# Optimization experiments

Hardware: AMD Instinct MI355X
Metric: run time of the kernel (lower is better)

Reference implementation:

```python
import jax
import jax.numpy as jnp
from jax import lax

D_MODEL = 1024
BATCH = 4
SEQ = 4096
DEPTH = 2

GRID_W = 64
CTX_LEN = 256
Q_BLOCK = 128
ROPE_THETA = 10000.0
NORM_EPS = 1e-6

GQA_HEADS = 8
GQA_KV_HEADS = 2
GQA_GROUP = GQA_HEADS // GQA_KV_HEADS
GQA_HEAD_DIM = 64
GQA_SCALE = GQA_HEAD_DIM ** -0.5

RWKV_HEADS = 8
RWKV_HEAD = 64
RWKV_DIM = RWKV_HEADS * RWKV_HEAD
DECAY_LORA = 64
AAA_LORA = 64
GATE_LORA = 128
LNX_EPS = 64e-5

MLA_HEADS = 8
Q_LORA = 384
KV_LORA = 256
QK_NOPE = 64
QK_ROPE = 32
V_HEAD = 64
MLA_SCALE = (QK_NOPE + QK_ROPE) ** -0.5

N_BRANCH = 3
BRANCH_W = 512
D_FF = 4 * D_MODEL

RWKV_SPLITS = (RWKV_DIM, RWKV_DIM, RWKV_DIM, 2 * DECAY_LORA, 2 * AAA_LORA, GATE_LORA)
RWKV_IN = 3 * RWKV_DIM + 2 * DECAY_LORA + 2 * AAA_LORA + GATE_LORA
SPLIT_SIZES = (GQA_HEADS * GQA_HEAD_DIM, GQA_KV_HEADS * GQA_HEAD_DIM, GQA_KV_HEADS * GQA_HEAD_DIM,
               RWKV_IN, Q_LORA, KV_LORA, QK_ROPE, N_BRANCH * D_MODEL)
N_IN = sum(SPLIT_SIZES)


def split_last(t, sizes):
    out, start = [], 0
    for s in sizes:
        out.append(t[..., start:start + s])
        start += s
    return out


def rms_norm(x, gain, eps=NORM_EPS):
    xf = x.astype(jnp.float32)
    y = xf * lax.rsqrt(jnp.mean(xf * xf, axis=-1, keepdims=True) + eps)
    return (y * gain.astype(jnp.float32)).astype(x.dtype)


def modulate(h, shift, scale):
    return h * (1.0 + scale) + shift


def rope_1d(x, pos):
    n = x.shape[-1] // 2
    inv_freq = ROPE_THETA ** (-jnp.arange(n, dtype=jnp.float32) / n)
    ang = pos.astype(jnp.float32)[:, None] * inv_freq[None, :]
    cos = jnp.cos(ang)[None, :, None, :]
    sin = jnp.sin(ang)[None, :, None, :]
    xf = x.astype(jnp.float32)
    x1, x2 = xf[..., :n], xf[..., n:]
    return jnp.concatenate([x1 * cos - x2 * sin, x1 * sin + x2 * cos], axis=-1).astype(x.dtype)


def axial_rope(x, rows, cols):
    half = x.shape[-1] // 2
    return jnp.concatenate([rope_1d(x[..., :half], rows), rope_1d(x[..., half:], cols)], axis=-1)


def block_attention(q, k, v, scale):
    b, t, hk, g, dq = q.shape
    nb = t // Q_BLOCK
    qb = jnp.moveaxis(q.reshape(b, nb, Q_BLOCK, hk, g, dq), 1, 0)

    def one_block(qi):
        s = jnp.einsum('bqhgd,bkhd->bhgqk', qi, k, preferred_element_type=jnp.float32) * scale
        p = jax.nn.softmax(s, axis=-1).astype(v.dtype)
        return jnp.einsum('bhgqk,bkhe->bqhge', p, v)

    o = lax.map(one_block, qb)
    return jnp.moveaxis(o, 0, 1).reshape(b, t, hk, g, v.shape[-1])


def gqa_branch(p_ctx, p_lat, q_gain, k_gain, pos, ctx_out):
    def heads(t, n):
        return t.reshape(t.shape[0], t.shape[1], n, GQA_HEAD_DIM)

    def keys_values(p, pos_):
        k = rms_norm(heads(p[1], GQA_KV_HEADS), k_gain)
        if pos_ is not None:
            k = axial_rope(k, *pos_)
        return k, heads(p[2], GQA_KV_HEADS)

    def queries(p, pos_):
        q = rms_norm(heads(p[0], GQA_HEADS), q_gain)
        if pos_ is not None:
            q = axial_rope(q, *pos_)
        return q.reshape(q.shape[0], q.shape[1], GQA_KV_HEADS, GQA_GROUP, GQA_HEAD_DIM)

    k_c, v_c = keys_values(p_ctx, None)
    k_l, v_l = keys_values(p_lat, pos)
    b, t = p_lat[0].shape[:2]
    y_lat = block_attention(queries(p_lat, pos), jnp.concatenate([k_c, k_l], axis=1),
                            jnp.concatenate([v_c, v_l], axis=1), GQA_SCALE).reshape(b, t, GQA_HEADS * GQA_HEAD_DIM)
    y_ctx = None
    if ctx_out:
        bc, tc = p_ctx[0].shape[:2]
        y_ctx = block_attention(queries(p_ctx, None), k_c, v_c, GQA_SCALE).reshape(bc, tc, GQA_HEADS * GQA_HEAD_DIM)
    return y_ctx, y_lat


def centred_shift(u, mu):
    zero = jnp.zeros_like(u[:, :1])
    prev = jnp.concatenate([zero, u[:, :-1]], axis=1)
    nxt = jnp.concatenate([u[:, 1:], zero], axis=1)
    return u + mu[0] * (prev - u) + mu[1] * (nxt - u)


def wkv7_scan(state0, r, decay, k, v, a_vec, b_vec, reverse, emit):
    def step(S, inp):
        r_t, w_t, k_t, v_t, a_t, b_t = inp
        sa = jnp.einsum('bhvk,bhk->bhv', S, a_t)
        S = S * w_t[:, :, None, :] + sa[..., None] * b_t[:, :, None, :] + v_t[..., None] * k_t[:, :, None, :]
        y = jnp.einsum('bhvk,bhk->bhv', S, r_t) if emit else None
        return S, y

    xs = tuple(jnp.moveaxis(t, 1, 0) for t in (r, decay, k, v, a_vec, b_vec))
    S, ys = lax.scan(step, state0, xs, reverse=reverse)
    return S, (jnp.moveaxis(ys, 0, 1) if emit else None)


def rwkv7_branch(u_ctx, u_lat, w0, w2, a0, a2, g2, k_k, k_a, r_k, ln_w, ln_b, ctx_out):
    out_dtype = u_lat.dtype
    k_a_h = k_a.reshape(RWKV_HEADS, RWKV_HEAD).astype(jnp.float32)

    def heads(t):
        return t.reshape(t.shape[0], t.shape[1], RWKV_HEADS, RWKV_HEAD)

    def prep(u):
        r, k, v, wd, ad, gd = split_last(u.astype(jnp.float32), RWKV_SPLITS)
        kk = heads(k * k_k)
        kk = kk / jnp.maximum(jnp.sqrt(jnp.sum(kk * kk, axis=-1, keepdims=True)), 1e-12)
        return heads(r), heads(k), heads(v), kk, wd, ad, gd

    def direction_inputs(k, kk, wd, ad, d):
        wd_d = wd[..., d * DECAY_LORA:(d + 1) * DECAY_LORA]
        ad_d = ad[..., d * AAA_LORA:(d + 1) * AAA_LORA]
        w_log = -jax.nn.softplus(-(w0[d] + jnp.tanh(wd_d) @ w2[d])) - 0.5
        decay = heads(jnp.exp(-jnp.exp(w_log)))
        a = heads(jax.nn.sigmoid(a0[d] + ad_d @ a2[d]))
        k_d = k * (1.0 + (a - 1.0) * k_a_h)
        return decay, k_d, -kk, kk * a

    def bonus(r, k_d, v):
        return jnp.sum(r * k_d * r_k, axis=-1, keepdims=True) * v

    def finish(y, bon, gd):
        b, t = y.shape[:2]
        mu = jnp.mean(y, axis=-1, keepdims=True)
        var = jnp.mean(jnp.square(y - mu), axis=-1, keepdims=True)
        yn = ((y - mu) * lax.rsqrt(var + LNX_EPS)).reshape(b, t, RWKV_DIM) * ln_w + ln_b
        out = (yn + bon.reshape(b, t, RWKV_DIM)) * (jax.nn.sigmoid(gd) @ g2)
        return out.astype(out_dtype)

    r_c, k_c, v_c, kk_c, wd_c, ad_c, gd_c = prep(u_ctx)
    r_l, k_l, v_l, kk_l, wd_l, ad_l, gd_l = prep(u_lat)
    state0 = jnp.zeros((u_ctx.shape[0], RWKV_HEADS, RWKV_HEAD, RWKV_HEAD), jnp.float32)
    ys_c, bs_c, ys_l, bs_l = [], [], [], []
    for d in range(2):
        rev = d == 1
        dec_c, kd_c, av_c, bv_c = direction_inputs(k_c, kk_c, wd_c, ad_c, d)
        s_ctx, y_c = wkv7_scan(state0, r_c, dec_c, kd_c, v_c, av_c, bv_c, rev, ctx_out)
        dec_l, kd_l, av_l, bv_l = direction_inputs(k_l, kk_l, wd_l, ad_l, d)
        _, y_l = wkv7_scan(s_ctx, r_l, dec_l, kd_l, v_l, av_l, bv_l, rev, True)
        ys_l.append(y_l)
        bs_l.append(bonus(r_l, kd_l, v_l))
        if ctx_out:
            ys_c.append(y_c)
            bs_c.append(bonus(r_c, kd_c, v_c))
    y_lat = finish(ys_l[0] + ys_l[1], bs_l[0] + bs_l[1], gd_l)
    y_ctx = finish(ys_c[0] + ys_c[1], bs_c[0] + bs_c[1], gd_c) if ctx_out else None
    return y_ctx, y_lat


def mla_branch(p_ctx, p_lat, q_norm, q_up, kv_norm, kv_up, pos, ctx_out):
    def keys_values(p, pos_):
        kv_down, k_rope = p[1], p[2]
        b, t = kv_down.shape[:2]
        kv = (rms_norm(kv_down, kv_norm) @ kv_up).reshape(b, t, MLA_HEADS, QK_NOPE + V_HEAD)
        k_rope = k_rope[:, :, None, :]
        if pos_ is not None:
            k_rope = axial_rope(k_rope, *pos_)
        k = jnp.concatenate([kv[..., :QK_NOPE], jnp.broadcast_to(k_rope, (b, t, MLA_HEADS, QK_ROPE))], axis=-1)
        return k, kv[..., QK_NOPE:]

    def queries(p, pos_):
        q_down = p[0]
        b, t = q_down.shape[:2]
        q = (rms_norm(q_down, q_norm) @ q_up).reshape(b, t, MLA_HEADS, QK_NOPE + QK_ROPE)
        if pos_ is not None:
            q = jnp.concatenate([q[..., :QK_NOPE], axial_rope(q[..., QK_NOPE:], *pos_)], axis=-1)
        return q[:, :, :, None, :]

    k_c, v_c = keys_values(p_ctx, None)
    k_l, v_l = keys_values(p_lat, pos)
    b, t = p_lat[0].shape[:2]
    y_lat = block_attention(queries(p_lat, pos), jnp.concatenate([k_c, k_l], axis=1),
                            jnp.concatenate([v_c, v_l], axis=1), MLA_SCALE).reshape(b, t, MLA_HEADS * V_HEAD)
    y_ctx = None
    if ctx_out:
        bc, tc = p_ctx[0].shape[:2]
        y_ctx = block_attention(queries(p_ctx, None), k_c, v_c, MLA_SCALE).reshape(bc, tc, MLA_HEADS * V_HEAD)
    return y_ctx, y_lat


def merge_branches(ys, gate_logits, w_branch, w_out):
    d = w_out.shape[0]
    gates = jax.nn.sigmoid(gate_logits)
    mixed = gates[..., :d] * (ys[0] @ w_branch[0])
    for i in range(1, N_BRANCH):
        mixed = mixed + gates[..., i * d:(i + 1) * d] * (ys[i] @ w_branch[i])
    return mixed @ w_out


def sqrelu_mlp(h, w1, w2):
    return jnp.square(jax.nn.relu(h @ w1)) @ w2


def setup_inputs(seed: int = 0) -> dict:
    key = jax.random.key(seed)
    keys = iter(jax.random.split(key, 48))
    f32 = jnp.float32
    L, D = DEPTH, D_MODEL

    def normal(shape, scale):
        return jax.random.normal(next(keys), shape, f32) * scale

    def uniform(shape, lo, hi):
        return jax.random.uniform(next(keys), shape, f32, lo, hi)

    return {
        'x': normal((BATCH, SEQ, D), 1.0),
        'c': normal((BATCH, D), 1.0),
        'ctx': normal((BATCH, CTX_LEN, D), 1.0),
        'c_ctx': normal((D,), 1.0),
        'w_mod': normal((L, D, 6 * D), 0.5 * D ** -0.5),
        'b_mod': normal((L, 6 * D), 0.02),
        'g_norm1': 1.0 + normal((L, D), 0.02),
        'g_norm2': 1.0 + normal((L, D), 0.02),
        'w_in': normal((L, D, N_IN), D ** -0.5),
        'gqa_q_gain': 1.0 + normal((L, GQA_HEAD_DIM), 0.02),
        'gqa_k_gain': 1.0 + normal((L, GQA_HEAD_DIM), 0.02),
        'rwkv_shift_mu': uniform((L, 2, RWKV_IN), 0.0, 0.5),
        'rwkv_w0': uniform((L, 2, RWKV_DIM), -6.0, -1.0),
        'rwkv_w2': normal((L, 2, DECAY_LORA, RWKV_DIM), 0.1 * DECAY_LORA ** -0.5),
        'rwkv_a0': normal((L, 2, RWKV_DIM), 0.1),
# ... rest of the reference not shown
```

## Files before the change

kernel.hip:

```cpp
#include <hip/hip_runtime.h>
#include <hip/hip_bf16.h>
#include <cstdio>
#include <cstdint>

#ifndef ONE_LAUNCH
#define ONE_LAUNCH 1
#define P2_WGS 8
#endif

constexpr int DM = 1024, NB = 4, SEQ = 4096, CTX = 256, RPB = SEQ + CTX  , MROWS = NB * RPB  , HM = 2 * RPB  ;
constexpr int NIN = 6432, PPW = 3584  , NGATE = 3072;
constexpr int C_GQ = 0, C_GK = 512, C_GV = 640, C_RW = 768, C_QD = 2688, C_KVD = 3072, C_KR = 3328, C_GATE = 3360;
constexpr int RW_R = 0, RW_K = 512, RW_V = 1024, RW_WD = 1536, RW_AD = 1664, RW_GD = 1792, RWIN = 1920;
constexpr int DFF = 4096;
constexpr float NORM_EPS = 1e-6f, LNX_EPS = 64e-5f;

__device__ __forceinline__ int otid() { int t = threadIdx.x; asm volatile("" : "+v"(t)); return t; }
namespace pg8 {
#define PG8_LAS __attribute__((address_space(3)))
typedef unsigned short bf16_t;
typedef short bf16x8 __attribute__((ext_vector_type(8)));
typedef float f32x4 __attribute__((ext_vector_type(4)));
typedef unsigned u32x4 __attribute__((ext_vector_type(4)));
constexpr int BM = 256, BK = 64, HALF = 128, HTB = HALF * BK * 2, STAGE_BYTES = 8 * HTB, NXCD = 8, WGM = 8;
// ... 5 lines not shown
struct Unit { int pm, pn, ka; };
struct Gemm { const bf16_t* A; const bf16_t* Bt; int lda, ldb, K; };

struct TileOrder {
    int nM, nN, nwg, G, c, skipctx;
    __device__ void init(int nM_, int nN_, int G_, int c_, int skip_) { nM = nM_; nN = nN_; nwg = nM * nN; G = G_; c = c_; skipctx = skip_; }
    __device__ bool next(int i, Unit& u) const {
        const long L = (long)i * G + c; if (L >= nwg) return false;
        int wgid = (int)L; { const int q = nwg / NXCD, r = nwg % NXCD, xcd = wgid % NXCD, off = wgid / NXCD; wgid = (xcd < r ? xcd * (q + 1) : r * (q + 1) + (xcd - r) * q) + off; }
        const int nig = WGM * nN, gid = wgid / nig, fm = gid * WGM, gsz = (nM - fm) < WGM ? (nM - fm) : WGM;
        u.pm = fm + ((wgid % nig) % gsz); u.pn = (wgid % nig) / gsz; u.ka = 0;
        if (skipctx) u.pm = u.pm + u.pm / 16 + 1;
        return true;
    }
    __device__ __forceinline__ void a_ready(const Unit&) const {}
    __device__ __forceinline__ void done(const Unit&) const {}
};

struct CtxSplitOrder {
    int G, c, kslice;
    __device__ void init(int G_, int c_, int kslice_) { G = G_; c = c_; kslice = kslice_; }
    __device__ bool next(int i, Unit& u) const { const int L = i * G + c; if (L >= 64) return false; const int t = L >> 2; u.pm = (t >> 2) * 17; u.pn = t & 3; u.ka = (L & 3) * kslice; return true; }
    __device__ __forceinline__ void a_ready(const Unit&) const {}
    __device__ __forceinline__ void done(const Unit&) const {}
};
__device__ __forceinline__ unsigned cvt_pk_bf16(float lo, float hi) { unsigned r; asm volatile("v_cvt_pk_bf16_f32 %0, %1, %2" : "=v"(r) : "v"(lo), "v"(hi)); return r; }
__device__ __forceinline__ float bf_lo(unsigned w) { return __uint_as_float(w << 16); }
__device__ __forceinline__ float bf_hi(unsigned w) { return __uint_as_float(w & 0xffff0000u); }

enum { EPI_BF16 = 0, EPI_RELU2 = 1, EPI_SIGMOID = 2, EPI_ROWSCALE = 3, EPI_MLAQ = 4, EPI_GATEMUL0 = 5, EPI_GATEMUL = 6, EPI_RESID = 7 };
template <int MODE> struct Epi {
    static constexpr bool PERM = true, AFTER_DRAIN = false;
    bf16_t* O; int ldc;
    const float* rs;
    const bf16_t* G; int ldg;
    const float* tc; const float* ts;
    int first;
    int pm_off, kslice;
    float* part;
    const float* xsl; const float* xsc; float* xdl; float* xdc; const float* gate;
    __device__ __forceinline__ void operator()(const f32x4 (&acc)[2][2][4][2], const Unit& u, int wr, int wc, int fr, int fq) const {
        const int col0 = u.pn * BM + wc * 32 + 8 * fq;
        if constexpr (MODE == EPI_RESID) {
            const int gpm = u.pm + pm_off, b = gpm / 17, t = gpm % 17;
            const float* xs = (t == 0) ? xsc + (size_t)(b * CTX) * DM : xsl + (size_t)(b * SEQ + (t - 1) * 256) * DM;
            float* xd = (t == 0) ? xdc + (size_t)(b * CTX) * DM : xdl + (size_t)(b * SEQ + (t - 1) * 256) * DM;
            const float* gv = gate + (size_t)((t == 0) ? 4 : b) * 6144;
            f32x4 g[2][2];
#pragma unroll
            for (int bj = 0; bj < 2; ++bj)
#pragma unroll
                for (int n = 0; n < 2; ++n) g[bj][n] = *(const f32x4*)(gv + col0 + bj * HALF + 4 * n);
#pragma unroll
            for (int ai = 0; ai < 2; ++ai)
#pragma unroll
                for (int m = 0; m < 4; ++m) { const size_t ro = (size_t)(ai * HALF + wr * 64 + m * 16 + fr) * DM + col0;
#pragma unroll
                    for (int bj = 0; bj < 2; ++bj)
#pragma unroll
                        for (int n = 0; n < 2; ++n) {
                            if (u.ka != 0) *(f32x4*)(part + (size_t)(u.ka / kslice - 1) * 1048576 + (size_t)(b * CTX) * DM + ro + bj * HALF + 4 * n) = g[bj][n] * acc[ai][bj][m][n];
                            else { const f32x4 xv = *(const f32x4*)(xs + ro + bj * HALF + 4 * n);
                                *(f32x4*)(xd + ro + bj * HALF + 4 * n) = xv + g[bj][n] * acc[ai][bj][m][n]; } } }
        } else {
            const int row0 = u.pm * BM + wr * 64 + fr;
#pragma unroll
            for (int ai = 0; ai < 2; ++ai)
#pragma unroll
                for (int m = 0; m < 4; ++m) { const int row = row0 + ai * HALF + m * 16; bf16_t* rowp = O + (size_t)row * ldc + col0;
                    float rsc = 1.f; int pr = 0, pc = 0; bool lat = false;
                    if constexpr (MODE == EPI_ROWSCALE || MODE == EPI_MLAQ) rsc = rs[row];
                    if constexpr (MODE == EPI_MLAQ) { const int s = row % RPB; lat = s >= CTX; const int tt = s - CTX; pr = (tt >> 6) & 63; pc = tt & 63; }
#pragma unroll
                    for (int bj = 0; bj < 2; ++bj) { f32x4 v0 = acc[ai][bj][m][0], v1 = acc[ai][bj][m][1];
                        if constexpr (MODE == EPI_RELU2) {
#pragma unroll
                            for (int e = 0; e < 4; ++e) { float a = fmaxf(v0[e], 0.f), b = fmaxf(v1[e], 0.f); v0[e] = a * a; v1[e] = b * b; } }
                        if constexpr (MODE == EPI_SIGMOID) {
#pragma unroll
                            for (int e = 0; e < 4; ++e) { v0[e] = 1.f / (1.f + __expf(-v0[e])); v1[e] = 1.f / (1.f + __expf(-v1[e])); } }
                        if constexpr (MODE == EPI_ROWSCALE || MODE == EPI_MLAQ) { v0 = v0 * rsc; v1 = v1 * rsc; }
                        if constexpr (MODE == EPI_MLAQ) {
                            const int g32 = u.pn * 8 + bj * 4 + wc;
                            if (g32 % 3 == 2) {
                                f32x4 p0, p1;
#pragma unroll
                                for (int e = 0; e < 4; ++e) { p0[e] = __shfl_xor(v0[e], 16); p1[e] = __shfl_xor(v1[e], 16); }
                                if (lat) { const int pos = (fq < 2) ? pr : pc; const f32x4 c0 = *(const f32x4*)(tc + pos * 8), c1 = *(const f32x4*)(tc + pos * 8 + 4), s0 = *(const f32x4*)(ts + pos * 8), s1 = *(const f32x4*)(ts + pos * 8 + 4);
                                    if ((fq & 1) == 0) { v0 = v0 * c0 - p0 * s0; v1 = v1 * c1 - p1 * s1; } else { v0 = p0 * s0 + v0 * c0; v1 = p1 * s1 + v1 * c1; } }
                            } }
                        if constexpr (MODE == EPI_GATEMUL0 || MODE == EPI_GATEMUL) {
                            const u32x4 gw = *(const u32x4*)(G + (size_t)row * ldg + col0 + bj * HALF);
                            v0[0] *= bf_lo(gw.x); v0[1] *= bf_hi(gw.x); v0[2] *= bf_lo(gw.y); v0[3] *= bf_hi(gw.y); v1[0] *= bf_lo(gw.z); v1[1] *= bf_hi(gw.z); v1[2] *= bf_lo(gw.w); v1[3] *= bf_hi(gw.w);
                            if (MODE == EPI_GATEMUL && !first) { const u32x4 ow = *(const u32x4*)(rowp + bj * HALF);
                                v0[0] += bf_lo(ow.x); v0[1] += bf_hi(ow.x); v0[2] += bf_lo(ow.y); v0[3] += bf_hi(ow.y); v1[0] += bf_lo(ow.z); v1[1] += bf_hi(ow.z); v1[2] += bf_lo(ow.w); v1[3] += bf_hi(ow.w); } }
                        u32x4 w; w.x = cvt_pk_bf16(v0[0], v0[1]); w.y = cvt_pk_bf16(v0[2], v0[3]); w.z = cvt_pk_bf16(v1[0], v1[1]); w.w = cvt_pk_bf16(v1[2], v1[3]);
                        *(u32x4*)(rowp + bj * HALF) = w; } }
        }
    }
};

template <class EpiT, class Sched, bool ALIGN_EPI>
// ... 550 lines not shown
#undef VRD
#undef KRD
#undef ENDW
#undef GAP3
#undef GAP2
#undef GAPB
#undef STEP
}
#undef A9_SBAR
#undef A9_PIN
#undef A9_MFMA
#undef A9_WAIT_BAR
}

constexpr size_t MiB = 1u << 20;
constexpr size_t WS_CTL = 0, CTL_BYTES = 1 * MiB;
constexpr size_t WS_MOD = 1 * MiB;
constexpr size_t WS_T16C = WS_MOD + 256 * 1024, WS_T16S = WS_T16C + 4096, WS_T8C = WS_T16S + 4096, WS_T8S = WS_T8C + 2048;
constexpr size_t WS_RSQ = WS_MOD + 320 * 1024, WS_RSKV = WS_RSQ + 64 * 1024;
constexpr size_t WS_TAB = WS_MOD + 512 * 1024;
constexpr size_t WS_WT = 3 * MiB;
constexpr size_t WT_IN = 0, WT_G = WT_IN + (size_t)PPW * DM * 2, WT_QU = WT_G + (size_t)NGATE * DM * 2, WT_KVU = WT_QU + (size_t)768 * 384 * 2, WT_BR = WT_KVU + (size_t)1024 * 256 * 2,
                 WT_OUT = WT_BR + (size_t)3 * DM * 512 * 2, WT_F1 = WT_OUT + (size_t)DM * DM * 2, WT_F2 = WT_F1 + (size_t)DFF * DM * 2, WT_END = WT_F2 + (size_t)DM * DFF * 2;
static_assert(WT_END <= 36 * MiB, "weights");
constexpr size_t WS_CTXX = WS_WT + 36 * MiB;
constexpr size_t WS_XN = WS_CTXX + 4 * MiB;
constexpr size_t WS_HALF = WS_XN + 34 * MiB;
constexpr int NUNIT = 32 * (RPB / 32);
constexpr size_t H_PP = 0, H_QM = H_PP + (size_t)HM * PPW * 2, H_KVM = H_QM + (size_t)HM * 768 * 2, H_MO = H_KVM + (size_t)HM * 1024 * 2, H_PHI = H_MO + (size_t)HM * 512 * 2,
                 H_PSI = H_PHI + (size_t)NUNIT * 8192, H_GC = H_PSI + (size_t)NUNIT * 8192, H_END = H_GC + (size_t)NUNIT * 256;
constexpr size_t WS_END = WS_HALF + H_END;
static_assert(WS_END + 12 * MiB <= 256 * MiB, "workspace (the 12 MiB after WS_END hold transient scratch: pass-3 parking / split-K slabs)");
constexpr size_t WS_GB = WS_HALF + H_PHI, WS_MIX = WS_GB + (size_t)HM * 3 * DM * 2;
constexpr size_t WS_HID = WS_HALF;
static_assert(WS_MIX + (size_t)HM * DM * 2 <= WS_HALF + H_GC && WS_HID + (size_t)MROWS * DFF * 2 <= WS_END, "overlays");
constexpr int CW_BAR = 4096, CW_ATT = 16384;

#define GAS __attribute__((address_space(1)))
#define LAS __attribute__((address_space(3)))
typedef unsigned short bf16;
typedef unsigned v4u __attribute__((ext_vector_type(4)));
typedef float f32x4 __attribute__((ext_vector_type(4)));
typedef float f32x8 __attribute__((ext_vector_type(8)));
#define LDS_WAIT() asm volatile("s_waitcnt lgkmcnt(0)" ::: "memory")
__device__ __forceinline__ unsigned f2bf(float f) { unsigned u = __builtin_bit_cast(unsigned, f); return (u + 0x7fffu + ((u >> 16) & 1u)) >> 16; }
__device__ __forceinline__ unsigned pk2(float lo, float hi) { return f2bf(lo) | (f2bf(hi) << 16); }
__device__ __forceinline__ float bf2f(unsigned short h) { return __uint_as_float((unsigned)h << 16); }

#define XB_TMO      128
#define XB_XCNT(j)  (256  + 64 * (j))
#define XB_XSUB(j)  (1280 + 64 * (j))
#define XB_XGEN(j)  (2304 + 64 * (j))
#define XB_TOP      3328
#define XB_TOPGEN   3392
#define XCD_BAR_WORDS 3456
#define XB_SPIN_CAP (1u << 22)
__device__ __forceinline__ unsigned xb_ld(unsigned* p)              { return __hip_atomic_load(p, __ATOMIC_RELAXED, __HIP_MEMORY_SCOPE_AGENT); }
__device__ __forceinline__ unsigned xb_add(unsigned* p, unsigned v) { return __hip_atomic_fetch_add(p, v, __ATOMIC_RELAXED, __HIP_MEMORY_SCOPE_AGENT); }
__device__ __forceinline__ unsigned xb_xcc_id() { return (unsigned)__builtin_amdgcn_s_getreg((3 << 11) | 20) & 0xFu; }
#define XB_SPIN(cond, bar) do { unsigned _sp = 0; while (cond) { __builtin_amdgcn_s_sleep(1); \
    if ((++_sp & 255u) == 0u) { if (xb_ld(&(bar)[XB_TMO])) break; if (_sp > XB_SPIN_CAP) { atomicAdd(&(bar)[XB_TMO], 1u); break; } } } } while (0)
struct XcdBarrier { unsigned* bar; unsigned x; volatile LAS unsigned* st; };
__device__ __forceinline__ XcdBarrier xcd_barrier_post(unsigned* bar, volatile LAS unsigned* st) {
    XcdBarrier b; b.bar = bar; b.x = xb_xcc_id(); b.st = st;
    if (threadIdx.x == 0) (void)xb_add(&bar[XB_XCNT(b.x)], 1u);
    return b;
// ... 47 lines not shown
__device__ __forceinline__ const float* inp(int i) { const CAS Args* ap = (const CAS Args*)__builtin_amdgcn_kernarg_segment_ptr(); asm volatile("" : "+s"(ap)); return ap->in[i]; }
struct Frame {
    LAS unsigned char* lds; unsigned char* ldsg;
    unsigned* ctl; unsigned char* ws; float* out;
    int G, bid;
};
#define FTID() otid()
#define FLANE() (otid() & 63)
#define FWAVE() __builtin_amdgcn_readfirstlane(otid() >> 6)
__device__ __forceinline__ float wave_sum(float v) {
#pragma unroll
    for (int o = 1; o < 64; o <<= 1) v += __shfl_xor(v, o);
    return v;
}
__device__ __forceinline__ const float* xrow_ptr(const float* xl, const float* xc, int m) { const int b = m / RPB, s = m % RPB; return (s < CTX) ? xc + (size_t)(b * CTX + s) * DM : xl + (size_t)(b * SEQ + s - CTX) * DM; }

__device__ __forceinline__ void p0_transpose_item(const float* W, int ldw, int col0, int Kd, int N, bf16* WT, const float* kscale, LAS unsigned* scr, int item, int lane, int ldwt) {
    const int nblk = (N + 63) / 64, kb = item / nblk, nb = item % nblk, k0 = 64 * kb, n0 = 64 * nb, c = lane & 15, r4 = lane >> 4;
    const bool valid = n0 + 4 * c < N;
#pragma unroll
    for (int i = 0; i < 8; ++i) { const int k = 8 * i + 2 * r4; f32x4 a = (f32x4){0.f, 0.f, 0.f, 0.f}, bq = a;
        if (valid) { a = *(const f32x4*)(W + (size_t)(k0 + k) * ldw + col0 + n0 + 4 * c); bq = *(const f32x4*)(W + (size_t)(k0 + k + 1) * ldw + col0 + n0 + 4 * c); }
        if (kscale) { a = a * kscale[k0 + k]; bq = bq * kscale[k0 + k + 1]; }
#pragma unroll
        for (int e = 0; e < 4; ++e) scr[(4 * c + e) * 33 + (k >> 1)] = pk2(a[e], bq[e]); }
    LDS_WAIT(); asm volatile("" ::: "memory");
#pragma unroll
    for (int t = 0; t < 8; ++t) { const int n = (lane >> 3) + 8 * t, j = lane & 7; const LAS unsigned* p = scr + n * 33 + 4 * j;
        v4u o; o.x = p[0]; o.y = p[1]; o.z = p[2]; o.w = p[3];
        if (n0 + n < N) *(v4u*)(WT + (size_t)(n0 + n) * ldwt + k0 + 8 * j) = o; }
    LDS_WAIT(); asm volatile("" ::: "memory");
}

constexpr int WI_A = 16 * 53, WI_B = 16 * 48, WI_C2 = 6 * 12, WI_D = 4 * 16, WI_E = 8 * 16, WI_F = 16 * 16, WI_G = 16 * 64, WI_H = 64 * 16;
constexpr int WI_MIX = WI_A + WI_B + WI_C2 + WI_D + 3 * WI_E + WI_F, WI_ALL = WI_MIX + WI_G + WI_H;
__device__ __forceinline__ void weight_items(Frame& F, int l, int it0, int it1, int w, int nw);
__device__ __forceinline__ void ph_weights(Frame& F, int l) {
    unsigned char* wt = F.ws + WS_WT;
    if (l == 0) {
        LAS float* sl = (LAS float*)F.lds;
        LAS float* red = (LAS float*)(F.lds + 32768);
        for (int i = FTID(); i < 5 * 1024; i += 512) { const int j = i >> 10, k = i & 1023; const float c = (j < 4) ? inp(I_C)[j * 1024 + k] : inp(I_CCTX)[k]; sl[i] = c / (1.f + __expf(-c)); }
        __syncthreads();
        for (int it = F.bid; it < 2 * 96; it += F.G) {
            const int ll = it / 96, n0 = (it % 96) * 64;
            const float* wm = inp(I_WMOD) + (size_t)ll * 1024 * 6144 + n0 + FLANE();
            float a0 = 0, a1 = 0, a2 = 0, a3 = 0, a4 = 0;
            for (int k = FWAVE() * 128; k < FWAVE() * 128 + 128; ++k) { const float w = wm[(size_t)k * 6144]; a0 += sl[k] * w; a1 += sl[1024 + k] * w; a2 += sl[2048 + k] * w; a3 += sl[3072 + k] * w; a4 += sl[4096 + k] * w; }
            LAS float* r = red + FWAVE() * 320 + FLANE(); r[0] = a0; r[64] = a1; r[128] = a2; r[192] = a3; r[256] = a4;
            __syncthreads();
            if (FTID() < 320) { float s = 0; for (int w = 0; w < 8; ++w) s += red[w * 320 + FTID()]; const int j = FTID() >> 6, n = n0 + (FTID() & 63);
                ((float*)(F.ws + WS_MOD))[(size_t)(ll * 5 + j) * 6144 + n] = s + inp(I_BMOD)[ll * 6144 + n]; }
            __syncthreads();
        }
        if (F.bid == F.G - 1) {
            for (int i = FTID(); i < 64 * 16; i += 512) { const int pos = i >> 4, f = i & 15; const float ang = (float)pos * powf(10000.f, -(float)f / 16.f); ((float*)(F.ws + WS_T16C))[i] = cosf(ang); ((float*)(F.ws + WS_T16S))[i] = sinf(ang); }
            for (int i = FTID(); i < 64 * 8; i += 512) { const int pos = i >> 3, f = i & 7; const float ang = (float)pos * powf(10000.f, -(float)f / 8.f); ((float*)(F.ws + WS_T8C))[i] = cosf(ang); ((float*)(F.ws + WS_T8S))[i] = sinf(ang); }
        }
        __syncthreads();
    }
    {
        bf16* w2P = (bf16*)(F.ws + WS_TAB); bf16* a2B = (bf16*)(F.ws + WS_TAB + 131072); bf16* g2P = (bf16*)(F.ws + WS_TAB + 524288);
        const float* w2 = inp(I_W2) + (size_t)l * 2 * 64 * 512; const float* a2 = inp(I_A2) + (size_t)l * 2 * 64 * 512; const float* g2 = inp(I_G2R) + (size_t)l * 128 * 512;
        const float* mu = inp(I_MU) + (size_t)l * 2 * RWIN;
        for (int idx = F.bid * 512 + FTID(); idx < 65536; idx += F.G * 512) {
            { const int dh = idx >> 12, d = dh >> 3, hd = dh & 7, rem = idx & 4095, Ii = rem >> 11, J = (rem >> 10) & 1, S = (rem >> 9) & 1, ln = (rem >> 3) & 63, e = rem & 7;
              const int i = 32 * Ii + 16 * S + 8 * (e >> 2) + 4 * (ln >> 5) + (e & 3), k = 32 * J + (ln & 31);
              w2P[idx] = (bf16)f2bf(w2[(size_t)(d * 64 + i) * 512 + hd * 64 + k]); }
            { const int hd = idx >> 13, rem = idx & 8191, Ii = rem >> 11, Iv = (rem >> 10) & 1, S = (rem >> 9) & 1, ln = (rem >> 3) & 63, e = rem & 7;
              const int i = 32 * Ii + 16 * S + 8 * (e >> 2) + 4 * (ln >> 5) + (e & 3), v = 32 * Iv + (ln & 31);
              g2P[idx] = (bf16)f2bf(g2[(size_t)i * 512 + hd * 64 + v]); } }
        {   bf16* DF = (bf16*)(F.ws + WS_TAB + 655360);
            for (int idx = F.bid * 512 + FTID(); idx < 60 * 3 * 2 * 64 * 8; idx += F.G * 512) {
                const int e = idx & 7, ln = (idx >> 3) & 63, q = (idx >> 9) & 1, w = (idx >> 10) % 3, blk = idx / 3072, r = ln & 31, h = ln >> 5, cc = 32 * blk + r;
                const float m0 = mu[cc], m1 = mu[RWIN + cc]; const float cf = (w == 0) ? 1.f - m0 - m1 : (w == 1 ? m0 : m1);
                DF[idx] = (r == 16 * q + 8 * h + e) ? (bf16)f2bf(cf) : (bf16)0; } }
        for (int idx = F.bid * 512 + FTID(); idx < 196608; idx += F.G * 512) {
            const int dh = idx / 12288, rem = idx % 12288, w = rem >> 12, k = (rem >> 6) & 63, i = rem & 63, d = dh >> 3, hd = dh & 7;
            const float m0 = mu[RW_AD + d * 64 + i], m1 = mu[RWIN + RW_AD + d * 64 + i]; const float cf = (w == 0) ? 1.f - m0 - m1 : (w == 1 ? m0 : m1);
            a2B[idx] = (bf16)f2bf(a2[(size_t)(d * 64 + i) * 512 + hd * 64 + k] * cf); } }
    weight_items(F, l, 0, WI_MIX, F.bid * NWAVES + FWAVE(), F.G * NWAVES);
    { v4u* z = (v4u*)((bf16*)(wt + WT_IN) + (size_t)3360 * DM); const int nz = 224 * DM * 2 / 16; unsigned z0; asm volatile("v_mov_b32 %0, 0" : "=v"(z0));
      for (int i = F.bid * 512 + FTID(); i < nz; i += F.G * 512) z[i] = (v4u){z0, z0, z0, z0}; }
}
__device__ __forceinline__ void weight_items(Frame& F, int l, int it0, int it1, int w, int nw) {
    unsigned char* wt = F.ws + WS_WT;
    LAS unsigned* scr = (LAS unsigned*)(F.lds + FWAVE() * 16384);
    const float* win = inp(I_WIN) + (size_t)l * DM * NIN;
    constexpr int I_A = WI_A, I_B = WI_B, I_C2 = WI_C2, I_D = WI_D, I_E = WI_E, I_F = WI_F, I_G = WI_G;
    for (int it = it0 + w; it < it1; it += nw) {
        int r = it; const int lane = FLANE();
        if (r < I_A) { p0_transpose_item(win, NIN, 0, DM, 3360, (bf16*)(wt + WT_IN), nullptr, scr, r, lane, DM); continue; } r -= I_A;
        if (r < I_B) { p0_transpose_item(win, NIN, C_GATE, DM, NGATE, (bf16*)(wt + WT_G), nullptr, scr, r, lane, DM); continue; } r -= I_B;
        if (r < I_C2) { p0_transpose_item(inp(I_QUP) + (size_t)l * 384 * 768, 768, 0, 384, 768, (bf16*)(wt + WT_QU), inp(I_QNORM) + l * 384, scr, r, lane, 384); continue; } r -= I_C2;
        if (r < I_D) { p0_transpose_item(inp(I_KVUP) + (size_t)l * 256 * 1024, 1024, 0, 256, 1024, (bf16*)(wt + WT_KVU), inp(I_KVNORM) + l * 256, scr, r, lane, 256); continue; } r -= I_D;
        if (r < 3 * I_E) { const int i = r / I_E; p0_transpose_item(inp(I_WBR) + (size_t)(l * 3 + i) * 512 * DM, DM, 0, 512, DM, (bf16*)(wt + WT_BR) + (size_t)i * DM * 512, nullptr, scr, r % I_E, lane, 512); continue; } r -= 3 * I_E;
        if (r < I_F) { p0_transpose_item(inp(I_WOUT) + (size_t)l * DM * DM, DM, 0, DM, DM, (bf16*)(wt + WT_OUT), nullptr, scr, r, lane, DM); continue; } r -= I_F;
        if (r < I_G) { p0_transpose_item(inp(I_FF1) + (size_t)l * DM * DFF, DFF, 0, DM, DFF, (bf16*)(wt + WT_F1), nullptr, scr, r, lane, DM); continue; } r -= I_G;
        p0_transpose_item(inp(I_FF2) + (size_t)l * DFF * DM, DM, 0, DFF, DM, (bf16*)(wt + WT_F2), nullptr, scr, r, lane, DFF);
    }
}

__device__ __forceinline__ void ph_norm(Frame& F, int l, const float* xl, const float* xc, const float* g, int which, bool skipctx, const float* part = nullptr) {
    const int gw = F.bid * NWAVES + FWAVE(), NGW = F.G * NWAVES;
    const float* mod = (const float*)(F.ws + WS_MOD) + (size_t)l * 5 * 6144;
    bf16* XN = (bf16*)(F.ws + WS_XN);
    for (int m = gw; m < MROWS; m += NGW) {
        const int b = m / RPB, s = m % RPB; if (skipctx && s < CTX) continue;
        const f32x4* xr = (const f32x4*)xrow_ptr(xl, xc, m) + FLANE();
        const float* mv = mod + (size_t)((s < CTX) ? 4 : b) * 6144 + which * 3072;
        f32x4 v[4]; float ss = 0.f;
#pragma unroll
        for (int j = 0; j < 4; ++j) { v[j] = xr[64 * j];
            if (part && s < CTX) { const f32x4* pr = (const f32x4*)(part + (size_t)(b * CTX + s) * DM) + FLANE() + 64 * j; v[j] = v[j] + pr[0] + pr[262144] + pr[524288]; }
            ss += (v[j].x * v[j].x + v[j].y * v[j].y) + (v[j].z * v[j].z + v[j].w * v[j].w); }
        const float rstd = 1.f / sqrtf(wave_sum(ss) * (1.f / DM) + NORM_EPS);
        unsigned long long* o8 = (unsigned long long*)(XN + (size_t)m * DM) + FLANE();
#pragma unroll
        for (int j = 0; j < 4; ++j) { const int c = 4 * FLANE() + 256 * j; const f32x4 gg = *(const f32x4*)(g + c), sh = *(const f32x4*)(mv + c), sc = *(const f32x4*)(mv + 1024 + c);
            const f32x4 y = v[j] * rstd * gg * (sc + 1.0f) + sh;
            o8[64 * j] = (unsigned long long)pk2(y.x, y.y) | ((unsigned long long)pk2(y.z, y.w) << 32); }
    }
}
__device__ __forceinline__ void ph_final(Frame& F) {
    const int gw = F.bid * NWAVES + FWAVE(), NGW = F.G * NWAVES; const float* g = inp(I_GFIN);
    for (int m = gw; m < NB * SEQ; m += NGW) {
        f32x4* xr = (f32x4*)(F.out + (size_t)m * DM) + FLANE(); f32x4 v[4]; float ss = 0.f;
#pragma unroll
        for (int j = 0; j < 4; ++j) { v[j] = xr[64 * j]; ss += (v[j].x * v[j].x + v[j].y * v[j].y) + (v[j].z * v[j].z + v[j].w * v[j].w); }
        const float rstd = 1.f / sqrtf(wave_sum(ss) * (1.f / DM) + NORM_EPS);
#pragma unroll
        for (int j = 0; j < 4; ++j) { const f32x4 gg = *(const f32x4*)(g + 4 * FLANE() + 256 * j); xr[64 * j] = v[j] * rstd * gg; }
    }
// ... 512 lines not shown
    unsigned* ctr = F.ctl + CW_ATT + ((l * 2 + half) * 2 + rep) * 64;
    LAS unsigned* slot = (LAS unsigned*)(F.lds + MISC_OFF);
    const bf16* PP = (const bf16*)(F.ws + WS_HALF + H_PP); const bf16* QM = (const bf16*)(F.ws + WS_HALF + H_QM); const bf16* KVM = (const bf16*)(F.ws + WS_HALF + H_KVM);
    bf16* MO = (bf16*)(F.ws + WS_HALF + H_MO); bf16* DUM = (bf16*)(F.ws + WS_END);
    const int nunits = ctx_out ? 544 : 512;
    for (;;) {
        if (FTID() == 0) slot[0] = atomicAdd(ctr, 1u);
        __syncthreads();
        const int u = (int)slot[0];
        __syncthreads();
        if (u >= nunits) break;
        int type, bl, h, qb, nkeys, qrow0;
        if (u < 512) { type = u >> 8; const int v = u & 255; bl = v >> 7; h = (v >> 4) & 7; qb = v & 15; nkeys = RPB; qrow0 = bl * RPB + CTX + qb * 256; }
        else { const int v = u - 512; type = v >> 4; bl = (v >> 3) & 1; h = v & 7; qb = 0; nkeys = CTX; qrow0 = bl * RPB; }
        const int krow0 = bl * RPB;
        att::Args a;
        if (type == 0) {
            a.Q = QM + (size_t)qrow0 * 768 + h * 96; a.ldq = 768; a.K0 = KVM + (size_t)krow0 * 1024 + h * 128; a.ldk0 = 1024; a.K1 = PP + (size_t)krow0 * PPW + C_KR; a.ldk1 = PPW;
            a.V = KVM + (size_t)krow0 * 1024 + h * 128 + 64; a.ldv = 1024; a.O = (rep ? DUM : MO) + (size_t)qrow0 * 512 + h * 64; a.ldo = 512; a.nkeys = nkeys;
            a.rope_t0 = (u < 512) ? qb * 256 : -1; a.tc = (const float*)(F.ws + WS_T8C); a.ts = (const float*)(F.ws + WS_T8S);
            at96::Args b; b.Q = a.Q; b.ldq = a.ldq; b.K0 = a.K0; b.ldk0 = a.ldk0; b.K1 = a.K1; b.ldk1 = a.ldk1; b.V = a.V; b.ldv = a.ldv; b.O = a.O; b.ldo = a.ldo; b.nkeys = a.nkeys;
            b.rope_t0 = a.rope_t0; b.tc = a.tc; b.ts = a.ts;
            at96::unit(b, (char*)F.ldsg);
        } else {
            const int kvh = h >> 2;
            a.Q = PP + (size_t)qrow0 * PPW + C_GQ + h * 64; a.ldq = PPW; a.K0 = PP + (size_t)krow0 * PPW + C_GK + kvh * 64; a.ldk0 = PPW; a.K1 = a.K0; a.ldk1 = PPW;
            a.V = PP + (size_t)krow0 * PPW + C_GV + kvh * 64; a.ldv = PPW; a.O = rep ? DUM + (size_t)qrow0 * 512 + h * 64 : (bf16*)PP + (size_t)qrow0 * PPW + C_GQ + h * 64; a.ldo = rep ? 512 : PPW; a.nkeys = nkeys; a.rope_t0 = -1; a.tc = nullptr; a.ts = nullptr;
            at64::Args b; b.Q = a.Q; b.ldq = a.ldq; b.K = a.K0; b.ldk = a.ldk0; b.V = a.V; b.ldv = a.ldv; b.O = a.O; b.ldo = a.ldo; b.nkeys = a.nkeys;
            at64::unit(b, (char*)F.ldsg);
        }
    }
}

enum { OP_W0 = 0, OP_NORM1, OP_INPROJ, OP_PREP, OP_UP, OP_MIXER, OP_FINISH, OP_MERGE, OP_WOUT, OP_NORM2, OP_FFUP, OP_FFDOWN, OP_FINAL };
constexpr int N_PHASES = 36;
__global__ void __launch_bounds__(NWAVES * 64, 2) trunk_fwd(Args args) {
    extern __shared__ __attribute__((aligned(16))) unsigned char lds[];
    Frame F;
    F.lds = (LAS unsigned char*)lds; F.ldsg = lds;
    F.G = gridDim.x; F.bid = blockIdx.x; F.ws = args.ws; F.ctl = (unsigned*)(args.ws + WS_CTL); F.out = args.out;
    volatile LAS unsigned* MISC = (volatile LAS unsigned*)(F.lds + MISC_OFF);
    for (int u = threadIdx.x; u < 32; u += NWAVES * 64) MISC[u] = 0u;
    __syncthreads();
    const int lo = args.ph_lo, hi = args.ph_hi;
    XcdBarrier bar = xcd_barrier_post(F.ctl + CW_BAR, MISC + 8);
#ifdef EXTRA_OP
    for (int pp = 2 * lo; pp < 2 * hi; ++pp) { const int p = pp >> 1, rep = pp & 1;
#else
    for (int p = lo; p < hi; ++p) { const int rep = 0;
#endif
        GAS unsigned char* wsg_ = (GAS unsigned char*)args.ws; GAS float* outg_ = (GAS float*)args.out; int bid_ = blockIdx.x, G_ = gridDim.x;
        asm volatile("" : "+s"(wsg_), "+s"(outg_), "+s"(bid_), "+s"(G_));
        unsigned char* ws = (unsigned char*)wsg_; float* outp = (float*)outg_;
        F.ws = ws; F.out = outp; F.bid = bid_; F.G = G_; F.ctl = (unsigned*)(ws + WS_CTL);
        unsigned char* wt = ws + WS_WT; const bf16* XN = (const bf16*)(ws + WS_XN); float* ctxx = (float*)(ws + WS_CTXX);
        int op, l = 0, half = 0;
        if (p == 0) op = OP_W0; else if (p == N_PHASES - 1) op = OP_FINAL;
        else { const int q = p - 1, r = q % 17; l = q / 17; if (r == 0) op = OP_NORM1; else if (r <= 7) { half = 0; op = OP_INPROJ + (r - 1); } else if (r <= 13) { half = 1; op = OP_PREP + (r - 8); } else op = OP_NORM2 + (r - 14); }
#ifdef ONLY_OP
        op = ONLY_OP;
#endif
#ifdef EXTRA_OP
        if (rep && op != EXTRA_OP) continue;
#endif
        const float* xl = (l == 0) ? inp(I_X) : F.out; const float* xc = (l == 0) ? inp(I_CTX) : ctxx;
        const bool ctx_out = (l == 0);
        const int nMf = ctx_out ? 68 : 64, nMh = ctx_out ? 34 : 32, skipf = ctx_out ? 0 : 1;
        switch (op) {
        case OP_W0: ph_weights(F, 0); break;
        case OP_NORM1: if (l == 1) ph_weights(F, 1); ph_norm(F, l, xl, xc, inp(I_G1) + l * DM, 0, false, (l == 1) ? (const float*)(ws + WS_END) : nullptr); break;
#define RUN_INPROJ(hh) do { pg8::Gemm g_{XN + (size_t)(hh) * HM * DM, (const bf16*)(wt + WT_IN), DM, DM, DM}; pg8::TileOrder S_; S_.init(HM / 256, PPW / 256, F.G, F.bid, 0); \
            pg8::Epi<pg8::EPI_BF16> E_{}; E_.O = (bf16*)(ws + WS_HALF + H_PP); E_.ldc = PPW; pg8::gemm_phase<pg8::Epi<pg8::EPI_BF16>, pg8::TileOrder, true>(F.lds, g_, S_, E_); } while (0)
        case OP_INPROJ: RUN_INPROJ(half); break;
        case OP_PREP: if (rep == 0) ph_prep(F, l, half); ph_rwkv1(F, l); break;
        case OP_UP: {
            { pg8::Gemm g{(const bf16*)(ws + WS_HALF + H_PP) + C_QD, (const bf16*)(wt + WT_QU), PPW, 384, 384}; pg8::TileOrder S; S.init(HM / 256, 3, F.G, F.bid, 0);
              pg8::Epi<pg8::EPI_ROWSCALE> E{}; E.O = (bf16*)(ws + WS_HALF + H_QM); E.ldc = 768; E.rs = (const float*)(ws + WS_RSQ);
              pg8::gemm_phase<pg8::Epi<pg8::EPI_ROWSCALE>, pg8::TileOrder, true>(F.lds, g, S, E); }
            { pg8::Gemm g{(const bf16*)(ws + WS_HALF + H_PP) + C_KVD, (const bf16*)(wt + WT_KVU), PPW, 256, 256}; pg8::TileOrder S; S.init(HM / 256, 4, F.G, (F.bid + 102) % F.G, 0);
              pg8::Epi<pg8::EPI_ROWSCALE> E{}; E.O = (bf16*)(ws + WS_HALF + H_KVM); E.ldc = 1024; E.rs = (const float*)(ws + WS_RSKV);
              pg8::gemm_phase<pg8::Epi<pg8::EPI_ROWSCALE>, pg8::TileOrder, true>(F.lds, g, S, E); } } break;
        case OP_MIXER: ph_mixer(F, l, half, rep); break;
        case OP_FINISH: ph_rwkv3(F, l, ctx_out); break;
        case OP_MERGE: {
            { pg8::Gemm g{XN + (size_t)half * HM * DM, (const bf16*)(wt + WT_G), DM, DM, DM}; pg8::TileOrder S; S.init(nMh, 12, F.G, F.bid, skipf);
              pg8::Epi<pg8::EPI_SIGMOID> E{}; E.O = (bf16*)(ws + WS_GB); E.ldc = 3 * DM;
              pg8::gemm_phase<pg8::Epi<pg8::EPI_SIGMOID>, pg8::TileOrder, true>(F.lds, g, S, E); }
            xcd_barrier(bar);
            if (half == 0 && rep == 0 && F.bid >= nMh * 4) weight_items(F, l, WI_MIX, WI_ALL, (F.bid - nMh * 4) * NWAVES + FWAVE(), (F.G - nMh * 4) * NWAVES);
            for (int i = 0; i < 3; ++i) {
                const bf16* A = (i == 0) ? (const bf16*)(ws + WS_HALF + H_PP) + C_GQ : (i == 1) ? (const bf16*)(ws + WS_HALF + H_PP) + C_QD : (const bf16*)(ws + WS_HALF + H_MO);
                pg8::Gemm g{A, (const bf16*)(wt + WT_BR) + (size_t)i * DM * 512, (i == 2) ? 512 : PPW, 512, 512}; pg8::TileOrder S; S.init(nMh, 4, F.G, F.bid, skipf);
                pg8::Epi<pg8::EPI_GATEMUL> E{}; E.O = (bf16*)(ws + WS_MIX); E.ldc = DM; E.G = (const bf16*)(ws + WS_GB) + i * DM; E.ldg = 3 * DM; E.first = (i == 0);
                pg8::gemm_phase<pg8::Epi<pg8::EPI_GATEMUL>, pg8::TileOrder, true>(F.lds, g, S, E); }
            } break;
        case OP_WOUT: {
            pg8::Gemm g{(const bf16*)(ws + WS_MIX), (const bf16*)(wt + WT_OUT), DM, DM, DM}; pg8::TileOrder S; S.init(nMh, 4, F.G, F.bid, skipf);
            pg8::Epi<pg8::EPI_RESID> E{}; E.xsl = xl; E.xsc = xc; E.xdl = F.out; E.xdc = ctxx; E.gate = (const float*)(ws + WS_MOD) + (size_t)l * 5 * 6144 + 2048; E.pm_off = half * 34; E.part = nullptr; E.kslice = 1;
            pg8::gemm_phase<pg8::Epi<pg8::EPI_RESID>, pg8::TileOrder, true>(F.lds, g, S, E);
            if (half == 0) RUN_INPROJ(1);
            } break;
        case OP_NORM2: ph_norm(F, l, F.out, ctxx, inp(I_G2) + l * DM, 1, !ctx_out); break;
        case OP_FFUP: {
            pg8::Gemm g{XN, (const bf16*)(wt + WT_F1), DM, DM, DM}; pg8::TileOrder S; S.init(nMf, 16, F.G, F.bid, skipf);
            pg8::Epi<pg8::EPI_RELU2> E{}; E.O = (bf16*)(ws + WS_HID); E.ldc = DFF;
            pg8::gemm_phase<pg8::Epi<pg8::EPI_RELU2>, pg8::TileOrder, true>(F.lds, g, S, E); } break;
        case OP_FFDOWN: {
            pg8::Gemm g{(const bf16*)(ws + WS_HID), (const bf16*)(wt + WT_F2), DFF, DFF, DFF}; pg8::TileOrder S; S.init(64, 4, F.G, F.bid, 1);
            pg8::Epi<pg8::EPI_RESID> E{}; E.xsl = F.out; E.xsc = ctxx; E.xdl = F.out; E.xdc = ctxx; E.gate = (const float*)(ws + WS_MOD) + (size_t)l * 5 * 6144 + 5120; E.pm_off = 0; E.part = nullptr; E.kslice = 1;
            pg8::gemm_phase<pg8::Epi<pg8::EPI_RESID>, pg8::TileOrder, true>(F.lds, g, S, E);
            if (ctx_out) { pg8::Gemm g2{(const bf16*)(ws + WS_HID), (const bf16*)(wt + WT_F2), DFF, DFF, DFF / 4}; pg8::CtxSplitOrder S2; S2.init(F.G, F.bid, DFF / 4);
                E.part = (float*)(ws + WS_END); E.kslice = DFF / 4; pg8::gemm_phase<pg8::Epi<pg8::EPI_RESID>, pg8::CtxSplitOrder, true>(F.lds, g2, S2, E); } } break;
        default: ph_final(F); break;
        }
#ifdef EXTRA_OP
        if (pp + 1 < 2 * hi) xcd_barrier(bar);
#else
        if (p + 1 < hi) xcd_barrier(bar);
#endif
    }
}

extern "C" void kernel_launch(void* const* d_in, const int* in_sizes, int n_in, void* d_out, int out_size, void* d_ws, size_t ws_size, hipStream_t stream) {
    static int grid = 0;
    if (grid == 0) {
        if (n_in != 31 || out_size != NB * SEQ * DM || ws_size < WS_END + 12 * MiB) { fprintf(stderr, "kernel_launch: unexpected shapes (n_in %d out %d ws %zu, need ws >= %zu)\n", n_in, out_size, ws_size, (size_t)WS_END); grid = -1; return; }
        int dev = 0, cus = 0;
        if (hipGetDevice(&dev) != hipSuccess || hipDeviceGetAttribute(&cus, hipDeviceAttributeMultiprocessorCount, dev) != hipSuccess) { grid = -1; return; }
        if (hipFuncSetAttribute((const void*)trunk_fwd, hipFuncAttributeMaxDynamicSharedMemorySize, LDS_BYTES) != hipSuccess) { fprintf(stderr, "kernel_launch: hipFuncSetAttribute failed\n"); grid = -1; return; }
        grid = cus;
    }
    if (grid < 0) return;
    (void)hipMemsetAsync((char*)d_ws + WS_CTL, 0, CTL_BYTES, stream);
    Args a{};
    for (int i = 0; i < 31; ++i) a.in[i] = (const float*)d_in[i];
    a.out = (float*)d_out; a.ws = (unsigned char*)d_ws;
#if ONE_LAUNCH
    a.ph_lo = 0; a.ph_hi = N_PHASES;
    hipLaunchKernelGGL(trunk_fwd, dim3(grid), dim3(NWAVES * 64), LDS_BYTES, stream, a);
#else
    for (int p = 0; p < N_PHASES; ++p) { a.ph_lo = p; a.ph_hi = p + 1; hipLaunchKernelGGL(trunk_fwd, dim3(grid), dim3(NWAVES * 64), LDS_BYTES, stream, a); }
#endif
}
```

Measured before the change: 3.790 ms.

## Split gate GEMM into own phase overlapping RWKV finish and drop deferred weight prep

Moves the sigmoid gate-logit GEMM out of the merge phase into a new OP_GATE phase. When context output is active it skips the barrier after the RWKV finish phase, so CTAs beyond the first 16 start the gate GEMM while the finish work still runs. Gate outputs now go to three separate buffers placed in freed workspace regions instead of one interleaved buffer. The deferred weight-transpose work that used to fill idle CTAs during merge is moved back into the initial weight phase. This removes an intra-phase barrier and aims to overlap the finish and gate phases, at the cost of more work in phase 0 and relying on the finish phase being confined to the first 16 blocks.

```diff
diff --git a/kernel.hip b/kernel.hip
--- a/kernel.hip
+++ b/kernel.hip
@@ -61,6 +61,7 @@
 template <int MODE> struct Epi {
     static constexpr bool PERM = true, AFTER_DRAIN = false;
     bf16_t* O; int ldc;
+    bf16_t* O1; bf16_t* O2;
     const float* rs;
     const bf16_t* G; int ldg;
     const float* tc; const float* ts;
@@ -97,6 +98,7 @@
             for (int ai = 0; ai < 2; ++ai)
 #pragma unroll
                 for (int m = 0; m < 4; ++m) { const int row = row0 + ai * HALF + m * 16; bf16_t* rowp = O + (size_t)row * ldc + col0;
+                    if constexpr (MODE == EPI_SIGMOID) { const int bi = u.pn >> 2; rowp += (long)(bi & 1) * (O1 - O) + (long)(bi >> 1) * (O2 - O) - bi * 4 * BM; }
                     float rsc = 1.f; int pr = 0, pc = 0; bool lat = false;
                     if constexpr (MODE == EPI_ROWSCALE || MODE == EPI_MLAQ) rsc = rs[row];
                     if constexpr (MODE == EPI_MLAQ) { const int s = row % RPB; lat = s >= CTX; const int tt = s - CTX; pr = (tt >> 6) & 63; pc = tt & 63; }
@@ -713,6 +715,8 @@
 constexpr size_t WS_END = WS_HALF + H_END;
 static_assert(WS_END + 12 * MiB <= 256 * MiB, "workspace (the 12 MiB after WS_END hold transient scratch: pass-3 parking / split-K slabs)");
 constexpr size_t WS_GB = WS_HALF + H_PHI, WS_MIX = WS_GB + (size_t)HM * 3 * DM * 2;
+constexpr size_t WS_G0 = WS_HALF + H_KVM, WS_G1 = WS_HALF + H_PHI, WS_G2 = WS_G1 + (size_t)HM * DM * 2;
+static_assert(WS_G2 + (size_t)HM * DM * 2 <= WS_HALF + H_PSI, "gate buffers");
 constexpr size_t WS_HID = WS_HALF;
 static_assert(WS_MIX + (size_t)HM * DM * 2 <= WS_HALF + H_GC && WS_HID + (size_t)MROWS * DFF * 2 <= WS_END, "overlays");
 constexpr int CW_BAR = 4096, CW_ATT = 16384;
@@ -826,9 +830,6 @@
     LDS_WAIT(); asm volatile("" ::: "memory");
 }
 
-constexpr int WI_A = 16 * 53, WI_B = 16 * 48, WI_C2 = 6 * 12, WI_D = 4 * 16, WI_E = 8 * 16, WI_F = 16 * 16, WI_G = 16 * 64, WI_H = 64 * 16;
-constexpr int WI_MIX = WI_A + WI_B + WI_C2 + WI_D + 3 * WI_E + WI_F, WI_ALL = WI_MIX + WI_G + WI_H;
-__device__ __forceinline__ void weight_items(Frame& F, int l, int it0, int it1, int w, int nw);
 __device__ __forceinline__ void ph_weights(Frame& F, int l) {
     unsigned char* wt = F.ws + WS_WT;
     if (l == 0) {
@@ -873,16 +874,12 @@
             const int dh = idx / 12288, rem = idx % 12288, w = rem >> 12, k = (rem >> 6) & 63, i = rem & 63, d = dh >> 3, hd = dh & 7;
             const float m0 = mu[RW_AD + d * 64 + i], m1 = mu[RWIN + RW_AD + d * 64 + i]; const float cf = (w == 0) ? 1.f - m0 - m1 : (w == 1 ? m0 : m1);
             a2B[idx] = (bf16)f2bf(a2[(size_t)(d * 64 + i) * 512 + hd * 64 + k] * cf); } }
-    weight_items(F, l, 0, WI_MIX, F.bid * NWAVES + FWAVE(), F.G * NWAVES);
-    { v4u* z = (v4u*)((bf16*)(wt + WT_IN) + (size_t)3360 * DM); const int nz = 224 * DM * 2 / 16; unsigned z0; asm volatile("v_mov_b32 %0, 0" : "=v"(z0));
-      for (int i = F.bid * 512 + FTID(); i < nz; i += F.G * 512) z[i] = (v4u){z0, z0, z0, z0}; }
-}
-__device__ __forceinline__ void weight_items(Frame& F, int l, int it0, int it1, int w, int nw) {
-    unsigned char* wt = F.ws + WS_WT;
     LAS unsigned* scr = (LAS unsigned*)(F.lds + FWAVE() * 16384);
+    const int gw = F.bid * NWAVES + FWAVE(), NGW = F.G * NWAVES;
     const float* win = inp(I_WIN) + (size_t)l * DM * NIN;
-    constexpr int I_A = WI_A, I_B = WI_B, I_C2 = WI_C2, I_D = WI_D, I_E = WI_E, I_F = WI_F, I_G = WI_G;
-    for (int it = it0 + w; it < it1; it += nw) {
+    constexpr int I_A = 16 * 53, I_B = 16 * 48, I_C2 = 6 * 12, I_D = 4 * 16, I_E = 8 * 16, I_F = 16 * 16, I_G = 16 * 64, I_H = 64 * 16;
+    constexpr int NITEMS = I_A + I_B + I_C2 + I_D + 3 * I_E + I_F + I_G + I_H;
+    for (int it = gw; it < NITEMS; it += NGW) {
         int r = it; const int lane = FLANE();
         if (r < I_A) { p0_transpose_item(win, NIN, 0, DM, 3360, (bf16*)(wt + WT_IN), nullptr, scr, r, lane, DM); continue; } r -= I_A;
         if (r < I_B) { p0_transpose_item(win, NIN, C_GATE, DM, NGATE, (bf16*)(wt + WT_G), nullptr, scr, r, lane, DM); continue; } r -= I_B;
@@ -893,6 +890,8 @@
         if (r < I_G) { p0_transpose_item(inp(I_FF1) + (size_t)l * DM * DFF, DFF, 0, DM, DFF, (bf16*)(wt + WT_F1), nullptr, scr, r, lane, DM); continue; } r -= I_G;
         p0_transpose_item(inp(I_FF2) + (size_t)l * DFF * DM, DM, 0, DFF, DM, (bf16*)(wt + WT_F2), nullptr, scr, r, lane, DFF);
     }
+    { v4u* z = (v4u*)((bf16*)(wt + WT_IN) + (size_t)3360 * DM); const int nz = 224 * DM * 2 / 16; unsigned z0; asm volatile("v_mov_b32 %0, 0" : "=v"(z0));
+      for (int i = F.bid * 512 + FTID(); i < nz; i += F.G * 512) z[i] = (v4u){z0, z0, z0, z0}; }
 }
 
 __device__ __forceinline__ void ph_norm(Frame& F, int l, const float* xl, const float* xc, const float* g, int which, bool skipctx, const float* part = nullptr) {
@@ -1471,8 +1470,8 @@
     }
 }
 
-enum { OP_W0 = 0, OP_NORM1, OP_INPROJ, OP_PREP, OP_UP, OP_MIXER, OP_FINISH, OP_MERGE, OP_WOUT, OP_NORM2, OP_FFUP, OP_FFDOWN, OP_FINAL };
-constexpr int N_PHASES = 36;
+enum { OP_W0 = 0, OP_NORM1, OP_INPROJ, OP_PREP, OP_UP, OP_MIXER, OP_FINISH, OP_GATE, OP_MERGE, OP_WOUT, OP_NORM2, OP_FFUP, OP_FFDOWN, OP_FINAL };
+constexpr int N_PHASES = 40;
 __global__ void __launch_bounds__(NWAVES * 64, 2) trunk_fwd(Args args) {
     extern __shared__ __attribute__((aligned(16))) unsigned char lds[];
     Frame F;
@@ -1495,7 +1494,7 @@
         unsigned char* wt = ws + WS_WT; const bf16* XN = (const bf16*)(ws + WS_XN); float* ctxx = (float*)(ws + WS_CTXX);
         int op, l = 0, half = 0;
         if (p == 0) op = OP_W0; else if (p == N_PHASES - 1) op = OP_FINAL;
-        else { const int q = p - 1, r = q % 17; l = q / 17; if (r == 0) op = OP_NORM1; else if (r <= 7) { half = 0; op = OP_INPROJ + (r - 1); } else if (r <= 13) { half = 1; op = OP_PREP + (r - 8); } else op = OP_NORM2 + (r - 14); }
+        else { const int q = p - 1, r = q % 19; l = q / 19; if (r == 0) op = OP_NORM1; else if (r <= 8) { half = 0; op = OP_INPROJ + (r - 1); } else if (r <= 15) { half = 1; op = OP_PREP + (r - 9); } else op = OP_NORM2 + (r - 16); }
 #ifdef ONLY_OP
         op = ONLY_OP;
 #endif
@@ -1520,17 +1519,17 @@
               pg8::Epi<pg8::EPI_ROWSCALE> E{}; E.O = (bf16*)(ws + WS_HALF + H_KVM); E.ldc = 1024; E.rs = (const float*)(ws + WS_RSKV);
               pg8::gemm_phase<pg8::Epi<pg8::EPI_ROWSCALE>, pg8::TileOrder, true>(F.lds, g, S, E); } } break;
         case OP_MIXER: ph_mixer(F, l, half, rep); break;
-        case OP_FINISH: ph_rwkv3(F, l, ctx_out); break;
+        case OP_FINISH: ph_rwkv3(F, l, ctx_out); if (ctx_out) __syncthreads(); break;
+        case OP_GATE: {
+            const int gs = ctx_out ? 16 : 0;
+            if (F.bid >= gs) { pg8::Gemm g{XN + (size_t)half * HM * DM, (const bf16*)(wt + WT_G), DM, DM, DM}; pg8::TileOrder S; S.init(nMh, 12, F.G - gs, F.bid - gs, skipf);
+                pg8::Epi<pg8::EPI_SIGMOID> E{}; E.O = (bf16*)(ws + WS_G0); E.O1 = (bf16*)(ws + WS_G1); E.O2 = (bf16*)(ws + WS_G2); E.ldc = DM;
+                pg8::gemm_phase<pg8::Epi<pg8::EPI_SIGMOID>, pg8::TileOrder, true>(F.lds, g, S, E); } } break;
         case OP_MERGE: {
-            { pg8::Gemm g{XN + (size_t)half * HM * DM, (const bf16*)(wt + WT_G), DM, DM, DM}; pg8::TileOrder S; S.init(nMh, 12, F.G, F.bid, skipf);
-              pg8::Epi<pg8::EPI_SIGMOID> E{}; E.O = (bf16*)(ws + WS_GB); E.ldc = 3 * DM;
-              pg8::gemm_phase<pg8::Epi<pg8::EPI_SIGMOID>, pg8::TileOrder, true>(F.lds, g, S, E); }
-            xcd_barrier(bar);
-            if (half == 0 && rep == 0 && F.bid >= nMh * 4) weight_items(F, l, WI_MIX, WI_ALL, (F.bid - nMh * 4) * NWAVES + FWAVE(), (F.G - nMh * 4) * NWAVES);
             for (int i = 0; i < 3; ++i) {
                 const bf16* A = (i == 0) ? (const bf16*)(ws + WS_HALF + H_PP) + C_GQ : (i == 1) ? (const bf16*)(ws + WS_HALF + H_PP) + C_QD : (const bf16*)(ws + WS_HALF + H_MO);
                 pg8::Gemm g{A, (const bf16*)(wt + WT_BR) + (size_t)i * DM * 512, (i == 2) ? 512 : PPW, 512, 512}; pg8::TileOrder S; S.init(nMh, 4, F.G, F.bid, skipf);
-                pg8::Epi<pg8::EPI_GATEMUL> E{}; E.O = (bf16*)(ws + WS_MIX); E.ldc = DM; E.G = (const bf16*)(ws + WS_GB) + i * DM; E.ldg = 3 * DM; E.first = (i == 0);
+                pg8::Epi<pg8::EPI_GATEMUL> E{}; E.O = (bf16*)(ws + WS_MIX); E.ldc = DM; E.G = (const bf16*)(ws + ((i == 0) ? WS_G0 : (i == 1) ? WS_G1 : WS_G2)); E.ldg = DM; E.first = (i == 0);
                 pg8::gemm_phase<pg8::Epi<pg8::EPI_GATEMUL>, pg8::TileOrder, true>(F.lds, g, S, E); }
             } break;
         case OP_WOUT: {
@@ -1552,6 +1551,7 @@
                 E.part = (float*)(ws + WS_END); E.kslice = DFF / 4; pg8::gemm_phase<pg8::Epi<pg8::EPI_RESID>, pg8::CtxSplitOrder, true>(F.lds, g2, S2, E); } } break;
         default: ph_final(F); break;
         }
+        if (op == OP_FINISH && ctx_out) continue;
 #ifdef EXTRA_OP
         if (pp + 1 < 2 * hi) xcd_barrier(bar);
 #else
```

Result: faster. 3.714 ms (-2.0%).
